# Kernel tuning notes

Hardware: AMD Instinct MI355X
Metric: run time of the kernel (lower is better)

The kernel has to match this reference:

```python
"""Hybrid interleaved decoder trunk: 4 post-norm (DeepNorm) layers alternating two token mixers.

Even layers: causal LongNet-style dilated sliding-window attention (every head evaluated under
the (window, dilation) patterns (128,1), (512,4), (2048,16), merged by softmax denominators) with ALiBi.
Odd layers: causal chunked gMLP spatial gating unit (chunks of 128, per-group 128x128 lower-triangular W_s).
Every layer: 4-head cross-attention into 256 memory tokens shares the mixer's combined input projection
and output projection; followed by a dense SwiGLU FFN.

Inputs : x (BATCH, SEQ, D_MODEL), mem (BATCH, 256, D_MODEL), per-layer weights.
Output : (BATCH, SEQ, D_MODEL).
"""
import jax, jax.numpy as jnp
from jax import lax

D_MODEL = 1024
BATCH = 32
SEQ = 2048
DEPTH = 4

N_MEM = 256
HEAD_DIM = 64
N_DIL_HEADS = 12
DIL_WIDTH = N_DIL_HEADS * HEAD_DIM
DIL_PATTERNS = ((128, 1), (512, 4), (2048, 16))
BLOCK = 128
N_SGU_GROUPS = 12
SGU_GROUP_DIM = 64
SGU_WIDTH = N_SGU_GROUPS * SGU_GROUP_DIM
CHUNK = 128
N_MEM_HEADS = 4
MEM_WIDTH = N_MEM_HEADS * HEAD_DIM
MIX_WIDTH = DIL_WIDTH + MEM_WIDTH
D_FF = ((-(-8 * D_MODEL // 3) + 255) // 256) * 256
DN_ALPHA = (2 * DEPTH) ** 0.25
DN_BETA = (8 * DEPTH) ** -0.25
N_A = (DEPTH + 1) // 2
N_B = DEPTH // 2
IN_A = 3 * DIL_WIDTH + MEM_WIDTH
IN_B = 2 * SGU_WIDTH + MEM_WIDTH
LN_EPS = 1e-5


def layer_norm(x, g, b):
    xf = x.astype(jnp.float32)
    mu = xf.mean(-1, keepdims=True)
    var = jnp.square(xf - mu).mean(-1, keepdims=True)
    y = (xf - mu) * lax.rsqrt(var + LN_EPS)
    return (y * g.astype(jnp.float32) + b.astype(jnp.float32)).astype(x.dtype)


def alibi_slopes(n):
    return jnp.exp2(-8.0 * (jnp.arange(n, dtype=jnp.float32) + 1.0) / n)


def band_pattern(q, k, v, slopes, window, dil):
    """Causal dilated band: query t attends t, t-dil, ..., t-window (keys gathered by stride).
    q,k,v: (B,S,H,Dh). Returns output (B,S,H,Dh) and log-sum-exp (B,S,H) in float32."""
    B, S, H, Dh = q.shape
    steps_max = window // dil
    L = S // dil
    n_blk = -(-L // BLOCK)
    Lp = n_blk * BLOCK
    def sub(t):
        return t.reshape(B, L, dil, H, Dh)
    qs = jnp.pad(sub(q), ((0, 0), (0, Lp - L), (0, 0), (0, 0), (0, 0)))
    qs = qs.reshape(B, n_blk, BLOCK, dil, H, Dh)
    def banded_keys(t):
        tp = jnp.pad(sub(t), ((0, 0), (BLOCK, Lp - L), (0, 0), (0, 0), (0, 0)))
        prev = tp[:, :Lp].reshape(B, n_blk, BLOCK, dil, H, Dh)
        cur = tp[:, BLOCK:].reshape(B, n_blk, BLOCK, dil, H, Dh)
        return jnp.concatenate([prev, cur], axis=2)
    kb = banded_keys(k)
    vb = banded_keys(v)
    s = jnp.einsum('bnqrhd,bnkrhd->bnrhqk', qs, kb).astype(jnp.float32) * (Dh ** -0.5)
    qi = jnp.arange(BLOCK)[:, None]
    ki = jnp.arange(2 * BLOCK)[None, :]
    steps = qi + BLOCK - ki
    key_idx = (jnp.arange(n_blk) * BLOCK)[:, None, None] - BLOCK + ki[None]
    valid = (steps >= 0) & (steps <= steps_max) & (key_idx >= 0)
    bias = -slopes[:, None, None] * (steps * dil).astype(jnp.float32)[None]
    s = s + bias[None, None, None]
    s = jnp.where(valid[None, :, None, None], s, -jnp.inf)
    m = s.max(-1, keepdims=True)
    p = jnp.exp(s - m)
    den = p.sum(-1)
    lse = m[..., 0] + jnp.log(den)
    o = jnp.einsum('bnrhqk,bnkrhd->bnqrhd', p.astype(v.dtype), vb)
    o = o / jnp.moveaxis(den, -1, 2)[..., None].astype(o.dtype)
    o = o.reshape(B, Lp, dil, H, Dh)[:, :L].reshape(B, S, H, Dh)
    lse = jnp.moveaxis(lse, -1, 2).reshape(B, Lp, dil, H)[:, :L].reshape(B, S, H)
    return o, lse


def dilated_attention(q, k, v):
    slopes = alibi_slopes(q.shape[2])
    outs, lses = [], []
    for window, dil in DIL_PATTERNS:
        o, lse = band_pattern(q, k, v, slopes, window, dil)
        outs.append(o)
        lses.append(lse)
    w = jax.nn.softmax(jnp.stack(lses, 0), axis=0).astype(q.dtype)
    return jnp.einsum('pbsh,pbshd->bshd', w, jnp.stack(outs, 0))


def causal_chunk_sgu(u, v, ln_g, ln_b, w_s, b_s):
    """u * (W_s v + b) within 128-position chunks; W_s lower-triangular per channel group."""
    B, S, _ = v.shape
    v = layer_norm(v, ln_g, ln_b)
    vc = v.reshape(B, S // CHUNK, CHUNK, N_SGU_GROUPS, SGU_GROUP_DIM)
    ws = w_s * jnp.tril(jnp.ones((CHUNK, CHUNK), w_s.dtype))
    mixed = jnp.einsum('gts,bnsgc->bntgc', ws, vc) + b_s.T[None, None, :, :, None]
    return u * mixed.reshape(B, S, SGU_WIDTH)


def memory_attention(qm, mk, mv):
    s = jnp.einsum('bshd,bmhd->bhsm', qm, mk).astype(jnp.float32) * (HEAD_DIM ** -0.5)
    p = jax.nn.softmax(s, axis=-1).astype(mv.dtype)
    return jnp.einsum('bhsm,bmhd->bshd', p, mv)


def setup_inputs(seed: int = 0) -> dict:
    key = jax.random.key(seed)
    ks = jax.random.split(key, 18)
    f32 = jnp.float32
    D = D_MODEL
    def nrm(k, shape, scale):
        return jax.random.normal(k, shape, f32) * scale
    return {
        "x": nrm(ks[0], (BATCH, SEQ, D), 1.0),
        "mem": nrm(ks[1], (BATCH, N_MEM, D), 1.0),
        "a_w_in": nrm(ks[2], (N_A, D, IN_A), D ** -0.5),
        "b_w_in": nrm(ks[3], (N_B, D, IN_B), D ** -0.5),
        "sgu_ln_g": 1.0 + nrm(ks[4], (N_B, SGU_WIDTH), 0.02),
        "sgu_ln_b": nrm(ks[5], (N_B, SGU_WIDTH), 0.02),
        "sgu_w_s": nrm(ks[6], (N_B, N_SGU_GROUPS, CHUNK, CHUNK), CHUNK ** -0.5),
        "sgu_b_s": 1.0 + nrm(ks[7], (N_B, N_SGU_GROUPS, CHUNK), 0.02),
        "w_mem_kv": nrm(ks[8], (DEPTH, D, 2 * MEM_WIDTH), D ** -0.5),
        "w_out": nrm(ks[9], (DEPTH, MIX_WIDTH, D), DN_BETA * MIX_WIDTH ** -0.5),
        "ln_mix_g": 1.0 + nrm(ks[10], (DEPTH, D), 0.02),
        "ln_mix_b": nrm(ks[11], (DEPTH, D), 0.02),
        "w_gate": nrm(ks[12], (DEPTH, D, D_FF), D ** -0.5),
        "w_up": nrm(ks[13], (DEPTH, D, D_FF), D ** -0.5),
        "w_down": nrm(ks[14], (DEPTH, D_FF, D), DN_BETA * D_FF ** -0.5),
        "ln_ffn_g": 1.0 + nrm(ks[15], (DEPTH, D), 0.02),
        "ln_ffn_b": nrm(ks[16], (DEPTH, D), 0.02),
    }


def reference(x, mem, a_w_in, b_w_in, sgu_ln_g, sgu_ln_b, sgu_w_s, sgu_b_s, w_mem_kv, w_out,
              ln_mix_g, ln_mix_b, w_gate, w_up, w_down, ln_ffn_g, ln_ffn_b):
    B, S, _ = x.shape
    for i in range(DEPTH):
        j = i // 2
        mk, mv = jnp.split(mem @ w_mem_kv[i], 2, axis=-1)
        mk = mk.reshape(B, N_MEM, N_MEM_HEADS, HEAD_DIM)
        mv = mv.reshape(B, N_MEM, N_MEM_HEADS, HEAD_DIM)
        if i % 2 == 0:
            h = x @ a_w_in[j]
            q, k, v, qm = jnp.split(h, [DIL_WIDTH, 2 * DIL_WIDTH, 3 * DIL_WIDTH], axis=-1)
            hs = (B, S, N_DIL_HEADS, HEAD_DIM)
            mix = dilated_attention(q.reshape(hs), k.reshape(hs), v.reshape(hs)).reshape(B, S, DIL_WIDTH)
        else:
            h = x @ b_w_in[j]
            u, v, qm = jnp.split(h, [SGU_WIDTH, 2 * SGU_WIDTH], axis=-1)
            mix = causal_chunk_sgu(jax.nn.gelu(u), jax.nn.gelu(v), sgu_ln_g[j], sgu_ln_b[j],
                                   sgu_w_s[j], sgu_b_s[j])
        mo = memory_attention(qm.reshape(B, S, N_MEM_HEADS, HEAD_DIM), mk, mv).reshape(B, S, MEM_WIDTH)
        y = jnp.concatenate([mix, mo], axis=-1) @ w_out[i]
        x = layer_norm(DN_ALPHA * x + y, ln_mix_g[i], ln_mix_b[i])
        f = (jax.nn.silu(x @ w_gate[i]) * (x @ w_up[i])) @ w_down[i]
        x = layer_norm(DN_ALPHA * x + f, ln_ffn_g[i], ln_ffn_b[i])
    return x
```

## Files before the change

### kernel.hip

```cpp
#include <hip/hip_runtime.h>
#include <cstdio>
#include <cstdint>
namespace pg8 {
#define PG8_LAS __attribute__((address_space(3)))
typedef unsigned short bf16_t;
typedef short bf16x8 __attribute__((ext_vector_type(8)));
typedef float f32x4 __attribute__((ext_vector_type(4)));
typedef unsigned u32x4 __attribute__((ext_vector_type(4)));
constexpr int BM = 256, BK = 64, HALF = 128, HTB = HALF * BK * 2  , STAGE_BYTES = 8 * HTB, NXCD = 8, WGM = 8;

__host__ __device__ __forceinline__ int lds_byte(int r, int c) { const int st = (r >> 4) * 2 + (c >> 5), rr = r & 15, cc = c & 31, ob = rr * 64 + cc * 2; return st * 1024 + (ob ^ (((ob >> 9) & 1) << 5)); }
__host__ __device__ __forceinline__ void stage_rc(int b, int& R, int& C) { const int st = b / 1024, sb = b % 1024, swz = sb ^ (((sb >> 9) & 1) << 5); R = (st >> 1) * 16 + swz / 64; C = (st & 1) * 32 + (swz % 64) / 2; }
__host__ __device__ __forceinline__ int perm32(int rho) { const int n = rho >> 4, i = rho & 15; return 8 * (i >> 2) + 4 * n + (i & 3); }

struct Unit { int pm, pn; };
struct Gemm { const bf16_t* A; const bf16_t* Bt; int M, N, K; };

struct StaticOrder {
    int nM, nN, nwg, G, c;
    __host__ __device__ void init(int M, int N, int G_, int c_) { nM = M / BM; nN = N / BM; nwg = nM * nN; G = G_; c = c_; }
    __host__ __device__ bool next(int i, Unit& u) const {
        const long L = (long)i * G + c; if (L >= nwg) return false;
        int wgid = (int)L; { const int q = nwg / NXCD, r = nwg % NXCD, xcd = wgid % NXCD, off = wgid / NXCD; wgid = (xcd < r ? xcd * (q + 1) : r * (q + 1) + (xcd - r) * q) + off; }
        const int nig = WGM * nN, gid = wgid / nig, fm = gid * WGM, gsz = (nM - fm) < WGM ? (nM - fm) : WGM;
// ... 74 lines not shown
#define PG8_STAGE(bufoff, gbase, voff) do { _Pragma("unroll") for (int _i = 0; _i < 2; ++_i) \
        __builtin_amdgcn_global_load_lds((const unsigned*)((const char*)(gbase) + (voff)[_i]), (PG8_LAS unsigned*)(lds + (bufoff) + ldsw + _i * 8192), 16, 0, 0); } while (0)
#define PG8_LDA(dst, b, h) do { _Pragma("unroll") for (int m = 0; m < 4; ++m) _Pragma("unroll") for (int k = 0; k < 2; ++k) dst[m][k] = *(const PG8_LAS bf16x8*)(lds + PG8_SA(b, h) + aoff + m * 2048 + k * 1024); } while (0)
#define PG8_LDB(dst, b, h) do { _Pragma("unroll") for (int n = 0; n < 2; ++n) _Pragma("unroll") for (int k = 0; k < 2; ++k) dst[n][k] = *(const PG8_LAS bf16x8*)(lds + PG8_SB(b, h) + boff + n * 2048 + k * 1024); } while (0)
#define PG8_MMA(ai, bj, At, Bt) do { __builtin_amdgcn_s_setprio(1); _Pragma("unroll") for (int m = 0; m < 4; ++m) _Pragma("unroll") for (int n = 0; n < 2; ++n) _Pragma("unroll") for (int k = 0; k < 2; ++k) \
        acc[ai][bj][m][n] = __builtin_amdgcn_mfma_f32_16x16x32_bf16(Bt[n][k], At[m][k], acc[ai][bj][m][n], 0, 0, 0); __builtin_amdgcn_s_setprio(0); } while (0)
#define PG8_WAIT_V(n) asm volatile("s_waitcnt vmcnt(" #n ")" ::: "memory")
#define PG8_WAIT_L(n) asm volatile("s_waitcnt lgkmcnt(" #n ")" ::: "memory")
#define PG8_BAR __builtin_amdgcn_s_barrier()
#define PG8_SCHED __builtin_amdgcn_sched_barrier(0)
    Unit cur, nxt; int ui = 0;
    if (!S.next(0, cur)) return;
    f32x4 acc[2][2][4][2];
#pragma unroll
    for (int a = 0; a < 2; ++a)
#pragma unroll
        for (int b = 0; b < 2; ++b)
#pragma unroll
            for (int m = 0; m < 4; ++m)
#pragma unroll
                for (int n = 0; n < 2; ++n) acc[a][b][m][n] = (f32x4){0.f, 0.f, 0.f, 0.f};
    bf16x8 At[4][2], B0[2][2], B1[2][2];
    const char* cA = (const char*)g.A + (size_t)cur.pm * tstep; const char* cB = (const char*)g.Bt + (size_t)cur.pn * tstep;
    S.a_ready(cur);
    if constexpr (SP2) {
        PG8_STAGE(PG8_SB(0, 0), cB, voffB); PG8_STAGE(PG8_SB(0, 1), cB + hstep, voffB); PG8_STAGE(PG8_SA(0, 0), cA, voffA); PG8_STAGE(PG8_SA(0, 1), cA + hstep, voffA);
        if (wr == 1) PG8_BAR;
        PG8_WAIT_V(2); PG8_BAR;
        PG8_STAGE(PG8_SB(1, 0), cB + kstep, voffB); PG8_STAGE(PG8_SA(1, 0), cA + kstep, voffA); PG8_STAGE(PG8_SB(1, 1), cB + hstep + kstep, voffB);
        PG8_WAIT_V(6); PG8_BAR;
    } else {
        PG8_STAGE(PG8_SB(0, 0), cB, voffB); PG8_STAGE(PG8_SA(0, 0), cA, voffA); PG8_STAGE(PG8_SB(0, 1), cB + hstep, voffB); PG8_STAGE(PG8_SA(0, 1), cA + hstep, voffA);
        if (wr == 1) PG8_BAR;
        PG8_WAIT_V(4); PG8_BAR;
        PG8_STAGE(PG8_SB(1, 0), cB + kstep, voffB); PG8_STAGE(PG8_SA(1, 0), cA + kstep, voffA); PG8_STAGE(PG8_SB(1, 1), cB + hstep + kstep, voffB);
        PG8_WAIT_V(6); PG8_BAR;
    }
    for (;;) {
        const bool has_next = S.next(ui + 1, nxt);
        const char* nA = has_next ? (const char*)g.A + (size_t)nxt.pm * tstep : cA; const char* nB = has_next ? (const char*)g.Bt + (size_t)nxt.pn * tstep : cB;
        for (int t = 0; t < nt; t += 2) {
            const bool last = (t == nt - 2);
            const char* a1 = cA + (size_t)(t + 1) * kstep;
            const char* a2 = last ? nA : cA + (size_t)(t + 2) * kstep; const char* b2 = last ? nB : cB + (size_t)(t + 2) * kstep;
            const char* a3 = a2 + kstep; const char* b3 = b2 + kstep;
            if (last && has_next) S.a_ready(nxt);
            if constexpr (SP2) {
            PG8_LDB(B0, 0, 0); PG8_LDB(B1, 0, 1); PG8_SCHED; PG8_LDA(At, 0, 0); PG8_STAGE(PG8_SA(1, 1), a1 + hstep, voffA);
            PG8_WAIT_V(8); PG8_WAIT_L(0); PG8_BAR; PG8_MMA(0, 0, At, B0); PG8_MMA(0, 1, At, B1); PG8_BAR; PG8_SCHED;
            PG8_LDA(At, 0, 1); PG8_STAGE(PG8_SB(0, 0), b2, voffB); PG8_STAGE(PG8_SB(0, 1), b2 + hstep, voffB); PG8_STAGE(PG8_SA(0, 0), a2, voffA);
            PG8_WAIT_V(8); PG8_WAIT_L(0); PG8_BAR; PG8_MMA(1, 0, At, B0); PG8_MMA(1, 1, At, B1); PG8_BAR; PG8_SCHED;
            PG8_LDB(B0, 1, 0); PG8_LDB(B1, 1, 1); PG8_SCHED; PG8_LDA(At, 1, 0); PG8_STAGE(PG8_SA(0, 1), a2 + hstep, voffA);
            PG8_WAIT_V(8); PG8_WAIT_L(0); PG8_BAR; PG8_MMA(0, 0, At, B0); PG8_MMA(0, 1, At, B1); PG8_BAR; PG8_SCHED;
            PG8_LDA(At, 1, 1); PG8_STAGE(PG8_SB(1, 0), b3, voffB); PG8_STAGE(PG8_SB(1, 1), b3 + hstep, voffB); PG8_STAGE(PG8_SA(1, 0), a3, voffA);
            PG8_WAIT_V(8); PG8_WAIT_L(0); PG8_BAR; PG8_MMA(1, 0, At, B0); PG8_MMA(1, 1, At, B1); PG8_BAR; PG8_SCHED;
            } else {
            PG8_LDB(B0, 0, 0); PG8_SCHED; PG8_LDA(At, 0, 0); PG8_STAGE(PG8_SA(1, 1), a1 + hstep, voffA);
            PG8_WAIT_L(8); PG8_BAR; PG8_WAIT_L(0); PG8_MMA(0, 0, At, B0); PG8_BAR; PG8_SCHED;
            PG8_LDB(B1, 0, 1); PG8_STAGE(PG8_SB(0, 0), b2, voffB);
            PG8_BAR; PG8_WAIT_L(0); PG8_MMA(0, 1, At, B1); PG8_BAR;
            PG8_LDA(At, 0, 1); PG8_STAGE(PG8_SA(0, 0), a2, voffA);
            PG8_BAR; PG8_WAIT_L(0); PG8_MMA(1, 0, At, B0); PG8_BAR; PG8_SCHED;
            PG8_STAGE(PG8_SB(0, 1), b2 + hstep, voffB);
            PG8_WAIT_V(6); PG8_BAR; PG8_MMA(1, 1, At, B1); PG8_BAR;
            PG8_LDB(B0, 1, 0); PG8_SCHED; PG8_LDA(At, 1, 0); PG8_STAGE(PG8_SA(0, 1), a2 + hstep, voffA);
            PG8_WAIT_L(8); PG8_BAR; PG8_WAIT_L(0); PG8_MMA(0, 0, At, B0); PG8_BAR; PG8_SCHED;
            PG8_LDB(B1, 1, 1); PG8_STAGE(PG8_SB(1, 0), b3, voffB);
            PG8_BAR; PG8_WAIT_L(0); PG8_MMA(0, 1, At, B1); PG8_BAR;
            PG8_LDA(At, 1, 1); PG8_STAGE(PG8_SA(1, 0), a3, voffA);
            PG8_BAR; PG8_WAIT_L(0); PG8_MMA(1, 0, At, B0); PG8_BAR; PG8_SCHED;
            PG8_STAGE(PG8_SB(1, 1), b3 + hstep, voffB);
            PG8_WAIT_V(6); PG8_BAR; PG8_MMA(1, 1, At, B1); PG8_BAR;
            }
        }
        if constexpr (ALIGN_EPI) { if (wr == 0) PG8_BAR; }
        if constexpr (!Epi::AFTER_DRAIN) { E(acc, cur, wr, wc, fr, fq); S.done(cur); }
        if (!has_next) break;
#pragma unroll
        for (int a = 0; a < 2; ++a)
#pragma unroll
            for (int b = 0; b < 2; ++b)
#pragma unroll
                for (int m = 0; m < 4; ++m)
#pragma unroll
                    for (int n = 0; n < 2; ++n) acc[a][b][m][n] = (f32x4){0.f, 0.f, 0.f, 0.f};
        cur = nxt; cA = nA; cB = nB; ++ui;
        if constexpr (ALIGN_EPI) { if (wr == 1) PG8_BAR; }
    }
    PG8_WAIT_V(0);
    if constexpr (!ALIGN_EPI) { if (wr == 0) PG8_BAR; }
    PG8_BAR;
    if constexpr (Epi::AFTER_DRAIN) { E.fused(acc, cur, wr, wc, fr, fq, lds, wid, lane); S.done(cur); }
#undef PG8_SA
#undef PG8_SB
#undef PG8_STAGE
#undef PG8_LDA
#undef PG8_LDB
#undef PG8_MMA
#undef PG8_WAIT_V
#undef PG8_WAIT_L
#undef PG8_BAR
#undef PG8_SCHED
}
}
#include <hip/hip_cooperative_groups.h>
namespace cg = cooperative_groups;
#define LAS __attribute__((address_space(3)))
typedef unsigned short bf16;
typedef float f32x4 __attribute__((ext_vector_type(4)));
typedef short bf16x8 __attribute__((ext_vector_type(8)));
typedef short s16x4 __attribute__((ext_vector_type(4)));
typedef unsigned u32x4 __attribute__((ext_vector_type(4)));
typedef unsigned u32x2 __attribute__((ext_vector_type(2)));
typedef short v4i16_t __attribute__((ext_vector_type(4)));

constexpr int NWAVES = 8, NTHR = 512;
constexpr int BATCH = 32, SEQ = 2048, D = 1024, M = BATCH * SEQ, NMEM = 256, MMEM = BATCH * NMEM;
constexpr int INA = 2560, INB = 1792, FF = 2816, FF2 = 5632, DEPTH = 4, DILW = 768;
constexpr float LN_EPS = 1e-5f, DN_ALPHA = 1.6817928305074290f  , LOG2E = 1.4426950408889634f;
constexpr size_t MiB = 1u << 20;
constexpr size_t WS_WINA = 1 * MiB;
constexpr size_t WS_WINB = WS_WINA + 10 * MiB;
constexpr size_t WS_WMKV = WS_WINB + 7 * MiB;
constexpr size_t WS_WOUT = WS_WMKV + 4 * MiB;
constexpr size_t WS_WFF = WS_WOUT + 8 * MiB;
constexpr size_t WS_WDN = WS_WFF + 44 * MiB;
constexpr size_t WS_WS = WS_WDN + 22 * MiB;
constexpr size_t WS_MEMB = WS_WS + 1 * MiB;
constexpr size_t WS_MKV = WS_MEMB + 16 * MiB;
constexpr size_t WS_XB = WS_MKV + 32 * MiB;
constexpr size_t WS_H = WS_XB + 128 * MiB;
constexpr size_t WS_MIX = WS_H + 320 * MiB;
constexpr size_t WS_PART = WS_MIX + 128 * MiB;
constexpr size_t WS_LSE = WS_PART + 192 * MiB;
constexpr size_t WS_END = WS_LSE + 9 * MiB;
static_assert(WS_H + (size_t)M * FF * 2 <= WS_PART, "HID overlay");
static_assert(WS_END <= 1024 * MiB, "ws");
constexpr int LDS_BYTES = 147456;

__device__ __forceinline__ unsigned f2bf(float f) { unsigned u = __builtin_bit_cast(unsigned, f); return (u + 0x7fffu + ((u >> 16) & 1u)) >> 16; }
__device__ __forceinline__ unsigned pk2(float lo, float hi) { return pg8::cvt_pk_bf16(lo, hi); }
__device__ __forceinline__ float bflo(unsigned w) { return __builtin_bit_cast(float, w << 16); }
__device__ __forceinline__ float bfhi(unsigned w) { return __builtin_bit_cast(float, w & 0xffff0000u); }
__device__ __forceinline__ int otid() { int t = threadIdx.x; asm volatile("" : "+v"(t)); return t; }
#define TIDS() const int tid = otid(), lane = tid & 63, wave = __builtin_amdgcn_readfirstlane(tid >> 6)
__device__ __forceinline__ float wave_sum(float v) {
#pragma unroll
    for (int o = 1; o < 64; o <<= 1) v += __shfl_xor(v, o);
    return v;
}
__device__ __forceinline__ s16x4 tr_read(const LAS unsigned char* p) { return __builtin_bit_cast(s16x4, __builtin_amdgcn_ds_read_tr16_b64_v4i16((LAS v4i16_t*)p)); }
__device__ __forceinline__ bf16x8 cat4(s16x4 a, s16x4 b) { bf16x8 r; r[0] = a[0]; r[1] = a[1]; r[2] = a[2]; r[3] = a[3]; r[4] = b[0]; r[5] = b[1]; r[6] = b[2]; r[7] = b[3]; return r; }

__device__ __forceinline__ void transpose_item(const float* W, int K, int N, bf16* dst, LAS float* scr, int k0, int n0, int lane) {
#pragma unroll 8
    for (int i = 0; i < 32; ++i) { const int kk = 2 * i + (lane >> 5); scr[kk * 33 + (lane & 31)] = W[(size_t)(k0 + kk) * N + n0 + (lane & 31)]; }
    asm volatile("s_waitcnt lgkmcnt(0)" ::: "memory");
    const int c = lane & 7;
#pragma unroll
    for (int j = 0; j < 4; ++j) { const int n = (lane >> 3) + 8 * j; const LAS float* s = scr + (8 * c) * 33 + n;
        u32x4 o; o.x = pk2(s[0 * 33], s[1 * 33]); o.y = pk2(s[2 * 33], s[3 * 33]); o.z = pk2(s[4 * 33], s[5 * 33]); o.w = pk2(s[6 * 33], s[7 * 33]);
        *(u32x4*)(dst + (size_t)n * K + k0 + 8 * c) = o; }
    asm volatile("s_waitcnt lgkmcnt(0)" ::: "memory");
}
struct Ptrs {
    const float *x, *mem, *a_w_in, *b_w_in, *sgu_g, *sgu_b, *sgu_ws, *sgu_bs, *w_mkv, *w_out, *ln1g, *ln1b, *w_gate, *w_up, *w_down, *ln2g, *ln2b;
    float* out; unsigned char* ws;
};
typedef __attribute__((address_space(4))) const unsigned char* kargp_t;
template <class T> __device__ __forceinline__ T karg(kargp_t kp, int off) { return *(const volatile __attribute__((address_space(4))) T*)(kp + off); }
#define KP(field) karg<decltype(Ptrs::field)>(kp, (int)__builtin_offsetof(Ptrs, field))
__device__ __forceinline__ void prologue(kargp_t kp, LAS unsigned char* lds, int tid, int lane, int wave) {
    LAS float* scr = (LAS float*)(lds + wave * 16384);
    const int gw = blockIdx.x * NWAVES + wave, NGW = gridDim.x * NWAVES;
    constexpr int I_A = 16 * 80, I_B = 16 * 56, I_M = 16 * 16, I_O = 16 * 32, I_G = 16 * 88, I_D = 44 * 32;
    constexpr int C_A = 2 * I_A, C_B = C_A + 2 * I_B, C_M = C_B + 4 * I_M, C_O = C_M + 4 * I_O, C_G = C_O + 8 * I_G, C_D = C_G + 4 * I_D;
    unsigned char* ws = KP(ws);
    for (int it = gw; it < C_D; it += NGW) {
        if (it < C_A) { const int j = it / I_A, r = it % I_A, kb = r / 80, nb = r % 80;
            transpose_item(KP(a_w_in) + (size_t)j * D * INA, D, INA, (bf16*)(ws + WS_WINA) + ((size_t)j * INA + 32 * nb) * D, scr, 64 * kb, 32 * nb, lane); }
        else if (it < C_B) { const int q = it - C_A, j = q / I_B, r = q % I_B, kb = r / 56, nb = r % 56;
            transpose_item(KP(b_w_in) + (size_t)j * D * INB, D, INB, (bf16*)(ws + WS_WINB) + ((size_t)j * INB + 32 * nb) * D, scr, 64 * kb, 32 * nb, lane); }
        else if (it < C_M) { const int q = it - C_B, j = q / I_M, r = q % I_M, kb = r / 16, nb = r % 16;
            transpose_item(KP(w_mkv) + (size_t)j * D * 512, D, 512, (bf16*)(ws + WS_WMKV) + ((size_t)j * 512 + 32 * nb) * D, scr, 64 * kb, 32 * nb, lane); }
        else if (it < C_O) { const int q = it - C_M, j = q / I_O, r = q % I_O, kb = r / 32, nb = r % 32;
            transpose_item(KP(w_out) + (size_t)j * D * D, D, D, (bf16*)(ws + WS_WOUT) + ((size_t)j * D + 32 * nb) * D, scr, 64 * kb, 32 * nb, lane); }
        else if (it < C_G) { const int q = it - C_O, jj = q / I_G, r = q % I_G, kb = r / 88, nb = r % 88, j = jj >> 1, up = jj & 1;
            const int n0 = 32 * nb, drow = 256 * (n0 >> 7) + (n0 & 127) + 128 * up;
            transpose_item((up ? KP(w_up) : KP(w_gate)) + (size_t)j * D * FF, D, FF, (bf16*)(ws + WS_WFF) + ((size_t)j * FF2 + drow) * D, scr, 64 * kb, n0, lane); }
        else { const int q = it - C_G, j = q / I_D, r = q % I_D, kb = r / 32, nb = r % 32;
            transpose_item(KP(w_down) + (size_t)j * FF * D, FF, D, (bf16*)(ws + WS_WDN) + ((size_t)j * D + 32 * nb) * FF, scr, 64 * kb, 32 * nb, lane); }
    }
    const size_t gt = (size_t)blockIdx.x * NTHR + tid, NGT = (size_t)gridDim.x * NTHR;
    const float* sgu_ws = KP(sgu_ws);
    for (size_t i = gt; i < (size_t)2 * 12 * 128 * 128 / 8; i += NGT) { const size_t e = i * 8; const int s0 = (int)(e & 127), t = (int)((e >> 7) & 127);
        const f32x4 a = *(const f32x4*)(sgu_ws + e), b = *(const f32x4*)(sgu_ws + e + 4); float v[8] = {a.x, a.y, a.z, a.w, b.x, b.y, b.z, b.w};
#pragma unroll
        for (int k = 0; k < 8; ++k) v[k] = (s0 + k <= t) ? v[k] : 0.f;
        u32x4 o; o.x = pk2(v[0], v[1]); o.y = pk2(v[2], v[3]); o.z = pk2(v[4], v[5]); o.w = pk2(v[6], v[7]); *(u32x4*)((bf16*)(ws + WS_WS) + e) = o; }
    const float* xin = KP(x); const float* memin = KP(mem);
    for (size_t i = gt; i < (size_t)M * D / 8; i += NGT) { const f32x4 a = *(const f32x4*)(xin + i * 8), b = *(const f32x4*)(xin + i * 8 + 4);
        u32x4 o; o.x = pk2(a.x, a.y); o.y = pk2(a.z, a.w); o.z = pk2(b.x, b.y); o.w = pk2(b.z, b.w); *(u32x4*)((bf16*)(ws + WS_XB) + i * 8) = o; }
    for (size_t i = gt; i < (size_t)MMEM * D / 8; i += NGT) { const f32x4 a = *(const f32x4*)(memin + i * 8), b = *(const f32x4*)(memin + i * 8 + 4);
        u32x4 o; o.x = pk2(a.x, a.y); o.y = pk2(a.z, a.w); o.z = pk2(b.x, b.y); o.w = pk2(b.z, b.w); *(u32x4*)((bf16*)(ws + WS_MEMB) + i * 8) = o; }
}

__device__ __forceinline__ void ln_phase(float* xio, const float* g, const float* b, bf16* xb, int lane, int wave) {
    const int gw = blockIdx.x * NWAVES + wave, NGW = gridDim.x * NWAVES;
    f32x4 gv[4], bv[4];
#pragma unroll
    for (int j = 0; j < 4; ++j) { gv[j] = *(const f32x4*)(g + 256 * j + 4 * lane); bv[j] = *(const f32x4*)(b + 256 * j + 4 * lane); }
    for (int m = gw; m < M; m += NGW) {
        float* xr = xio + (size_t)m * D + 4 * lane; f32x4 v[4]; float s = 0.f;
#pragma unroll
        for (int j = 0; j < 4; ++j) { v[j] = *(const f32x4*)(xr + 256 * j); s += (v[j].x + v[j].y) + (v[j].z + v[j].w); }
        const float mean = wave_sum(s) * (1.f / D); float s2 = 0.f;
#pragma unroll
        for (int j = 0; j < 4; ++j) { v[j] = v[j] - mean; s2 += (v[j].x * v[j].x + v[j].y * v[j].y) + (v[j].z * v[j].z + v[j].w * v[j].w); }
        const float rstd = 1.f / sqrtf(wave_sum(s2) * (1.f / D) + LN_EPS);
#pragma unroll
        for (int j = 0; j < 4; ++j) { const f32x4 y = v[j] * rstd * gv[j] + bv[j]; *(f32x4*)(xr + 256 * j) = y;
            if (xb) { u32x2 o; o.x = pk2(y.x, y.y); o.y = pk2(y.z, y.w); *(u32x2*)(xb + (size_t)m * D + 256 * j + 4 * lane) = o; } }
    }
}

constexpr int KROW = 144;
constexpr int ATT_K = 0, ATT_V = 256 * KROW;
template <int MODE>
__device__ __forceinline__ void attn_unit(LAS unsigned char* lds, const bf16* Qb, long qstride, const bf16* Kb, const bf16* Vb, long kvstride, int first_key, float slope2,
                                          bf16* Ob, long ostride, float* lse, long lsestride, int tid, int lane, int wave) {
    __syncthreads();
    {   u32x4 kq[4], vq[4];
#pragma unroll
        for (int i = 0; i < 4; ++i) { const int id = tid + NTHR * i, key = id >> 3, c = id & 7;
            if (key >= first_key) { kq[i] = *(const u32x4*)(Kb + (long)key * kvstride + c * 8); vq[i] = *(const u32x4*)(Vb + (long)key * kvstride + c * 8); } }
#pragma unroll
        for (int i = 0; i < 4; ++i) { const int id = tid + NTHR * i, key = id >> 3, c = id & 7;
            if (key >= first_key) { *(LAS u32x4*)(lds + ATT_K + key * KROW + c * 16) = kq[i]; *(LAS u32x4*)(lds + ATT_V + key * KROW + c * 16) = vq[i]; } }
    }
    const int i16 = lane & 15, quad = lane >> 4, qi = 16 * wave + i16;
    const bf16* qp = Qb + (long)qi * qstride + 8 * quad;
    const bf16x8 Q0 = *(const bf16x8*)qp, Q1 = *(const bf16x8*)(qp + 32);
    __syncthreads();
    const int kt_lo = (MODE == 0) ? ((wave > (first_key >> 4)) ? wave : (first_key >> 4)) : 0, kt_hi = (MODE == 0) ? wave + 8 : 15;
    float m_run = -1e30f, l_run = 0.f; f32x4 O[4];
#pragma unroll
    for (int dt = 0; dt < 4; ++dt) O[dt] = (f32x4){0.f, 0.f, 0.f, 0.f};
    const float scale = 0.125f * LOG2E;
    const LAS unsigned char* kbase = lds + ATT_K + i16 * KROW + 16 * quad;
    const LAS unsigned char* vbase = lds + ATT_V + (4 * quad + (i16 >> 2)) * KROW + 8 * (i16 & 3);
    for (int kp = kt_lo; kp <= kt_hi; kp += 2) {
        const int ta = kp; const bool hasb = (kp + 1 <= kt_hi); const int tb = hasb ? kp + 1 : kp;
        const bf16x8 ka0 = *(const LAS bf16x8*)(kbase + ta * 16 * KROW), ka1 = *(const LAS bf16x8*)(kbase + ta * 16 * KROW + 64);
        const bf16x8 kb0 = *(const LAS bf16x8*)(kbase + tb * 16 * KROW), kb1 = *(const LAS bf16x8*)(kbase + tb * 16 * KROW + 64);
        f32x4 sa = (f32x4){0.f, 0.f, 0.f, 0.f}, sb = (f32x4){0.f, 0.f, 0.f, 0.f};
        sa = __builtin_amdgcn_mfma_f32_16x16x32_bf16(ka0, Q0, sa, 0, 0, 0); sa = __builtin_amdgcn_mfma_f32_16x16x32_bf16(ka1, Q1, sa, 0, 0, 0);
        sb = __builtin_amdgcn_mfma_f32_16x16x32_bf16(kb0, Q0, sb, 0, 0, 0); sb = __builtin_amdgcn_mfma_f32_16x16x32_bf16(kb1, Q1, sb, 0, 0, 0);
        float s[8];
#pragma unroll
        for (int r = 0; r < 4; ++r) {
            if (MODE == 0) {
                const int sta = qi + 128 - (16 * ta + 4 * quad + r), stb = qi + 128 - (16 * tb + 4 * quad + r);
                s[r] = ((unsigned)sta <= 128u) ? sa[r] * scale - slope2 * (float)sta : -1e30f;
                s[4 + r] = (hasb && (unsigned)stb <= 128u) ? sb[r] * scale - slope2 * (float)stb : -1e30f;
            } else { s[r] = sa[r] * scale; s[4 + r] = sb[r] * scale; }
        }
        float mx = fmaxf(fmaxf(fmaxf(s[0], s[1]), fmaxf(s[2], s[3])), fmaxf(fmaxf(s[4], s[5]), fmaxf(s[6], s[7])));
        mx = fmaxf(mx, __shfl_xor(mx, 16)); mx = fmaxf(mx, __shfl_xor(mx, 32));
        const float m_new = fmaxf(m_run, mx), al = __builtin_amdgcn_exp2f(m_run - m_new);
        float p[8], ps = 0.f;
#pragma unroll
        for (int r = 0; r < 8; ++r) { p[r] = __builtin_amdgcn_exp2f(s[r] - m_new); ps += p[r]; }
        l_run = l_run * al + ps; m_run = m_new;
        bf16x8 pf; { u32x4 w; w.x = pk2(p[0], p[1]); w.y = pk2(p[2], p[3]); w.z = pk2(p[4], p[5]); w.w = pk2(p[6], p[7]); pf = __builtin_bit_cast(bf16x8, w); }
#pragma unroll
        for (int dt = 0; dt < 4; ++dt) {
            const s16x4 va = tr_read(vbase + ta * 16 * KROW + dt * 32), vb = tr_read(vbase + tb * 16 * KROW + dt * 32);
            O[dt] = O[dt] * al;
            O[dt] = __builtin_amdgcn_mfma_f32_16x16x32_bf16(cat4(va, vb), pf, O[dt], 0, 0, 0);
        }
    }
    float lt = l_run; lt += __shfl_xor(lt, 16); lt += __shfl_xor(lt, 32);
    const float inv = 1.0f / lt;
    bf16* op = Ob + (long)qi * ostride + 4 * quad;
#pragma unroll
    for (int dt = 0; dt < 4; ++dt) { u32x2 o; o.x = pk2(O[dt][0] * inv, O[dt][1] * inv); o.y = pk2(O[dt][2] * inv, O[dt][3] * inv); *(u32x2*)(op + 16 * dt) = o; }
    if (MODE == 0 && quad == 0) lse[(long)qi * lsestride] = m_run + __builtin_amdgcn_logf(lt);
}

__device__ __forceinline__ void dil_unit(int u, const bf16* H, unsigned char* ws, LAS unsigned char* lds, int tid, int lane, int wave) {
    const int j = u & 15, p = (u >> 4) % 3, bh = u / 48, h = bh % 12, b = bh / 12;
    const int lg = 2 * p, dil = 1 << lg, r = j & (dil - 1), n = j >> lg;
    const float slope = __builtin_amdgcn_exp2f(-8.0f * (float)(h + 1) / 12.0f);
    const long tok0 = (long)b * SEQ + (long)n * 128 * dil + r;
    const long ktok0 = tok0 - (long)128 * dil;
    const bf16* Qb = H + tok0 * INA + h * 64;
    const bf16* Kb = H + ktok0 * INA + DILW + h * 64;
    const bf16* Vb = H + ktok0 * INA + 2 * DILW + h * 64;
    bf16* part = (p == 0) ? (bf16*)(ws + WS_XB) : (bf16*)(ws + WS_PART) + (size_t)(p - 1) * M * DILW;
    float* lse = (float*)(ws + WS_LSE) + (size_t)p * M * 12;
    attn_unit<0>(lds, Qb, (long)dil * INA, Kb, Vb, (long)dil * INA, n == 0 ? 128 : 0, slope * (float)dil * LOG2E,
                 part + tok0 * DILW + h * 64, (long)dil * DILW, lse + tok0 * 12 + h, (long)dil * 12, tid, lane, wave);
}
__device__ __forceinline__ void mem_unit(int u, const bf16* H, int ldh, int qoff, int layer, unsigned char* ws, LAS unsigned char* lds, int tid, int lane, int wave) {
    const int hm = u & 3, qb = (u >> 2) & 15, b = u >> 6;
    const long tok0 = (long)b * SEQ + qb * 128;
    const bf16* Kb = (const bf16*)(ws + WS_MKV) + (long)b * NMEM * 2048 + layer * 512 + hm * 64;
    attn_unit<1>(lds, H + tok0 * ldh + qoff + hm * 64, ldh, Kb, Kb + 256, 2048, 0, 0.f,
                 (bf16*)(ws + WS_MIX) + tok0 * D + DILW + hm * 64, D, nullptr, 0, tid, lane, wave);
}
__device__ __forceinline__ void merge_phase(unsigned char* ws, int tid) {
    const size_t gt = (size_t)blockIdx.x * NTHR + tid, NGT = (size_t)gridDim.x * NTHR;
    const bf16* P0 = (const bf16*)(ws + WS_XB); const bf16* P1 = (const bf16*)(ws + WS_PART); const bf16* P2 = P1 + (size_t)M * DILW;
    const float* L = (const float*)(ws + WS_LSE); bf16* MIX = (bf16*)(ws + WS_MIX);
    for (size_t i = gt; i < (size_t)M * 96; i += NGT) { const size_t tok = i / 96; const int c8 = (int)(i % 96), h = c8 >> 3;
        const float l0 = L[tok * 12 + h], l1 = L[(size_t)M * 12 + tok * 12 + h], l2 = L[(size_t)2 * M * 12 + tok * 12 + h];
        const float mx = fmaxf(l0, fmaxf(l1, l2)); float w0 = __builtin_amdgcn_exp2f(l0 - mx), w1 = __builtin_amdgcn_exp2f(l1 - mx), w2 = __builtin_amdgcn_exp2f(l2 - mx);
        const float inv = 1.0f / (w0 + w1 + w2); w0 *= inv; w1 *= inv; w2 *= inv;
        const u32x4 a = *(const u32x4*)(P0 + tok * DILW + c8 * 8), b = *(const u32x4*)(P1 + tok * DILW + c8 * 8), c = *(const u32x4*)(P2 + tok * DILW + c8 * 8);
        u32x4 o;
#pragma unroll
        for (int k = 0; k < 4; ++k) { const float lo = w0 * bflo(a[k]) + w1 * bflo(b[k]) + w2 * bflo(c[k]), hi = w0 * bfhi(a[k]) + w1 * bfhi(b[k]) + w2 * bfhi(c[k]); o[k] = pk2(lo, hi); }
        *(u32x4*)(MIX + tok * D + c8 * 8) = o; }
}

constexpr int SGU_STAT = 0, SGU_VN = 1024, SGU_VNB = 128 * KROW;
__device__ __forceinline__ void sgu_unit(int u, int jl, const float* sgu_g, const float* sgu_b, const float* sgu_bs, unsigned char* ws, const bf16* H, LAS unsigned char* lds, int tid, int lane, int wave) {
    typedef float f32x2v __attribute__((ext_vector_type(2)));
    const long t0 = (long)u * 128;
    LAS f32x2v* ST = (LAS f32x2v*)(lds + SGU_STAT);
    __syncthreads();
    for (int tt = 0; tt < 16; ++tt) { const int t = 16 * wave + tt; const bf16* row = H + (t0 + t) * INB + DILW;
        const u32x4 a = *(const u32x4*)(row + 8 * lane); u32x4 b = (u32x4){0u, 0u, 0u, 0u}; if (lane < 32) b = *(const u32x4*)(row + 512 + 8 * lane);
        float s = 0.f;
#pragma unroll
        for (int k = 0; k < 4; ++k) s += bflo(a[k]) + bfhi(a[k]) + bflo(b[k]) + bfhi(b[k]);
        const float mean = wave_sum(s) * (1.f / 768.f); float q = 0.f;
#pragma unroll
        for (int k = 0; k < 4; ++k) { const float d0 = bflo(a[k]) - mean, d1 = bfhi(a[k]) - mean; q += d0 * d0 + d1 * d1; if (lane < 32) { const float d2 = bflo(b[k]) - mean, d3 = bfhi(b[k]) - mean; q += d2 * d2 + d3 * d3; } }
        const float rstd = 1.f / sqrtf(wave_sum(q) * (1.f / 768.f) + LN_EPS);
        if (lane == 0) ST[t] = (f32x2v){mean, rstd};
    }
    __syncthreads();
    const int i16 = lane & 15, quad = lane >> 4, t = 16 * wave + i16, nks = (wave >> 1) + 1;
    const float* lng = sgu_g + jl * DILW; const float* lnb = sgu_b + jl * DILW;
    for (int g = 0; g < 12; ++g) {
        LAS unsigned char* vn = lds + SGU_VN + (g & 1) * SGU_VNB;
#pragma unroll
        for (int i = 0; i < 2; ++i) { const int id = tid + NTHR * i, s = id >> 3, c = id & 7; const f32x2v st = ST[s];
            const u32x4 a = *(const u32x4*)(H + (t0 + s) * INB + DILW + g * 64 + c * 8);
            const f32x4 g0 = *(const f32x4*)(lng + g * 64 + c * 8), g1 = *(const f32x4*)(lng + g * 64 + c * 8 + 4), b0 = *(const f32x4*)(lnb + g * 64 + c * 8), b1 = *(const f32x4*)(lnb + g * 64 + c * 8 + 4);
            u32x4 o;
            o.x = pk2((bflo(a.x) - st.x) * st.y * g0.x + b0.x, (bfhi(a.x) - st.x) * st.y * g0.y + b0.y); o.y = pk2((bflo(a.y) - st.x) * st.y * g0.z + b0.z, (bfhi(a.y) - st.x) * st.y * g0.w + b0.w);
            o.z = pk2((bflo(a.z) - st.x) * st.y * g1.x + b1.x, (bfhi(a.z) - st.x) * st.y * g1.y + b1.y); o.w = pk2((bflo(a.w) - st.x) * st.y * g1.z + b1.z, (bfhi(a.w) - st.x) * st.y * g1.w + b1.w);
            *(LAS u32x4*)(vn + s * KROW + c * 16) = o; }
        __syncthreads();
        f32x4 acc[4];
#pragma unroll
        for (int ct = 0; ct < 4; ++ct) acc[ct] = (f32x4){0.f, 0.f, 0.f, 0.f};
        const bf16* wrow = (const bf16*)(ws + WS_WS) + ((size_t)(jl * 12 + g) * 128 + t) * 128 + 8 * quad;
        const LAS unsigned char* vb = vn + (8 * quad + (i16 >> 2)) * KROW + 8 * (i16 & 3);
        for (int ks = 0; ks < nks; ++ks) { const bf16x8 wf = *(const bf16x8*)(wrow + 32 * ks);
#pragma unroll
            for (int ct = 0; ct < 4; ++ct) { const s16x4 v0 = tr_read(vb + ks * 32 * KROW + ct * 32), v1 = tr_read(vb + ks * 32 * KROW + 4 * KROW + ct * 32);
                acc[ct] = __builtin_amdgcn_mfma_f32_16x16x32_bf16(cat4(v0, v1), wf, acc[ct], 0, 0, 0); } }
        const float bs = sgu_bs[(size_t)(jl * 12 + g) * 128 + t];
        const bf16* up = H + (t0 + t) * INB + g * 64 + 4 * quad; bf16* op = (bf16*)(ws + WS_MIX) + (t0 + t) * D + g * 64 + 4 * quad;
#pragma unroll
        for (int ct = 0; ct < 4; ++ct) { const u32x2 uu = *(const u32x2*)(up + 16 * ct);
            u32x2 o; o.x = pk2(bflo(uu.x) * (acc[ct][0] + bs), bfhi(uu.x) * (acc[ct][1] + bs)); o.y = pk2(bflo(uu.y) * (acc[ct][2] + bs), bfhi(uu.y) * (acc[ct][3] + bs));
            *(u32x2*)(op + 16 * ct) = o; }
    }
}

#ifndef MK_SPLIT
#define MK_SPLIT 0
#endif
__global__ void __launch_bounds__(NTHR, 2) fwd_kernel(Ptrs Pdummy, int ph_lo_, int ph_hi_) {
    extern __shared__ __attribute__((aligned(16))) unsigned char lds_raw[];
    LAS unsigned char* lds = (LAS unsigned char*)lds_raw;
    const kargp_t kp = (kargp_t)__builtin_amdgcn_kernarg_segment_ptr();
    int phase = 0;
#if MK_SPLIT
    const int ph_lo = ph_lo_, ph_hi = ph_hi_;
#define SEAM() do { ++phase; } while (0)
#define RUN (phase >= ph_lo && phase < ph_hi)
#else
    cg::grid_group grid = cg::this_grid();
#define SEAM() do { grid.sync(); } while (0)
#define RUN true
#endif
#define WSP(off) (KP(ws) + (off))
    if (RUN) { TIDS(); prologue(kp, lds, tid, lane, wave); }
    SEAM();
    if (RUN) {
        unsigned char* ws = KP(ws);
        pg8::Gemm g{(const bf16*)(ws + WS_MEMB), (const bf16*)(ws + WS_WMKV), MMEM, 2048, D}; pg8::StaticOrder S; S.init(MMEM, 2048, (int)gridDim.x, (int)blockIdx.x);
        pg8::EpiStore E{(bf16*)(ws + WS_MKV), 2048, 0};
        pg8::gemm_phase<pg8::EpiStore, pg8::StaticOrder, true, true>(lds, g, S, E);
    }
#pragma unroll 1
    for (int layer = 0; layer < DEPTH; ++layer) {
        const int jl = layer >> 1; const bool isA = (layer & 1) == 0;
        if (RUN) {
            unsigned char* ws = KP(ws); const int ldh = isA ? INA : INB;
            pg8::Gemm g{(const bf16*)(ws + WS_XB), isA ? (const bf16*)(ws + WS_WINA) + (size_t)jl * INA * D : (const bf16*)(ws + WS_WINB) + (size_t)jl * INB * D, M, ldh, D};
            pg8::StaticOrder S; S.init(M, ldh, (int)gridDim.x, (int)blockIdx.x);
            pg8::EpiStore E{(bf16*)(ws + WS_H), ldh, isA ? 0 : 6};
            pg8::gemm_phase<pg8::EpiStore, pg8::StaticOrder, true, true>(lds, g, S, E);
        }
        SEAM();
        if (isA) {
            if (RUN) {
                unsigned char* ws = KP(ws); const bf16* H = (const bf16*)(ws + WS_H);
                for (int u = blockIdx.x; u < 18432 + 2048; u += gridDim.x) { TIDS();
                    if (u < 18432) dil_unit(u, H, ws, lds, tid, lane, wave); else mem_unit(u - 18432, H, INA, 3 * DILW, layer, ws, lds, tid, lane, wave);
                }
            }
            SEAM();
            if (RUN) { TIDS(); (void)lane; (void)wave; merge_phase(KP(ws), tid); }
        } else {
            if (RUN) {
                unsigned char* ws = KP(ws); const bf16* H = (const bf16*)(ws + WS_H);
                const float* sg = KP(sgu_g); const float* sb = KP(sgu_b); const float* sbs = KP(sgu_bs);
                for (int u = blockIdx.x; u < 512 + 2048; u += gridDim.x) { TIDS();
                    if (u < 512) sgu_unit(u, jl, sg, sb, sbs, ws, H, lds, tid, lane, wave); else mem_unit(u - 512, H, INB, 2 * DILW, layer, ws, lds, tid, lane, wave);
                }
            }
        }
        SEAM();
        if (RUN) {
            __syncthreads();
            unsigned char* ws = KP(ws); float* out = KP(out); const float* base = (layer == 0) ? KP(x) : (const float*)out;
            pg8::Gemm g{(const bf16*)(ws + WS_MIX), (const bf16*)(ws + WS_WOUT) + (size_t)layer * D * D, M, D, D}; pg8::StaticOrder S; S.init(M, D, (int)gridDim.x, (int)blockIdx.x);
            pg8::EpiResid E{base, out, D, DN_ALPHA};
            pg8::gemm_phase<pg8::EpiResid, pg8::StaticOrder, true, true>(lds, g, S, E);
        }
        SEAM();
        if (RUN) { TIDS(); (void)tid; ln_phase(KP(out), KP(ln1g) + layer * D, KP(ln1b) + layer * D, (bf16*)WSP(WS_XB), lane, wave); }
        SEAM();
        if (RUN) {
            unsigned char* ws = KP(ws);
            pg8::Gemm g{(const bf16*)(ws + WS_XB), (const bf16*)(ws + WS_WFF) + (size_t)layer * FF2 * D, M, FF2, D}; pg8::StaticOrder S; S.init(M, FF2, (int)gridDim.x, (int)blockIdx.x);
            pg8::EpiSwiGLU E{(bf16*)(ws + WS_H), FF};
            pg8::gemm_phase<pg8::EpiSwiGLU, pg8::StaticOrder, true, true>(lds, g, S, E);
        }
        SEAM();
        if (RUN) {
            unsigned char* ws = KP(ws); float* out = KP(out);
            pg8::Gemm g{(const bf16*)(ws + WS_H), (const bf16*)(ws + WS_WDN) + (size_t)layer * D * FF, M, D, FF}; pg8::StaticOrder S; S.init(M, D, (int)gridDim.x, (int)blockIdx.x);
            pg8::EpiResid E{out, out, D, DN_ALPHA};
            pg8::gemm_phase<pg8::EpiResid, pg8::StaticOrder, true, true>(lds, g, S, E);
        }
        SEAM();
        if (RUN) { TIDS(); (void)tid; ln_phase(KP(out), KP(ln2g) + layer * D, KP(ln2b) + layer * D, layer + 1 < DEPTH ? (bf16*)WSP(WS_XB) : nullptr, lane, wave); }
        if (layer + 1 < DEPTH) SEAM();
    }
}

extern "C" void kernel_launch(void* const* d_in, const int* in_sizes, int n_in, void* d_out, int out_size, void* d_ws, size_t ws_size, hipStream_t stream) {
    static int grid = 0;
    if (grid == 0) {
        if (n_in != 17 || out_size != M * D || ws_size < WS_END) { fprintf(stderr, "kernel_launch: unexpected shapes (n_in %d out %d ws %zu)\n", n_in, out_size, ws_size); grid = -1; return; }
        int dev = 0, cus = 0, per_cu = 0;
        hipGetDevice(&dev); hipDeviceGetAttribute(&cus, hipDeviceAttributeMultiprocessorCount, dev);
        if (hipFuncSetAttribute((const void*)fwd_kernel, hipFuncAttributeMaxDynamicSharedMemorySize, LDS_BYTES) != hipSuccess) { fprintf(stderr, "kernel_launch: hipFuncSetAttribute failed\n"); grid = -1; return; }
        hipOccupancyMaxActiveBlocksPerMultiprocessor(&per_cu, (const void*)fwd_kernel, NTHR, LDS_BYTES);
        (void)hipGetLastError();
        if (per_cu < 1) per_cu = 1;
        grid = cus * per_cu;
        fprintf(stderr, "kernel_launch: grid %d (cus %d x %d)\n", grid, cus, per_cu);
    }
    if (grid < 0) return;
    Ptrs p{};
    p.x = (const float*)d_in[0]; p.mem = (const float*)d_in[1]; p.a_w_in = (const float*)d_in[2]; p.b_w_in = (const float*)d_in[3];
    p.sgu_g = (const float*)d_in[4]; p.sgu_b = (const float*)d_in[5]; p.sgu_ws = (const float*)d_in[6]; p.sgu_bs = (const float*)d_in[7];
    p.w_mkv = (const float*)d_in[8]; p.w_out = (const float*)d_in[9]; p.ln1g = (const float*)d_in[10]; p.ln1b = (const float*)d_in[11];
    p.w_gate = (const float*)d_in[12]; p.w_up = (const float*)d_in[13]; p.w_down = (const float*)d_in[14]; p.ln2g = (const float*)d_in[15]; p.ln2b = (const float*)d_in[16];
    p.out = (float*)d_out; p.ws = (unsigned char*)d_ws;
#if MK_SPLIT
    for (int ph = 0; ph < 64; ++ph) { int lo = ph, hi = ph + 1; hipLaunchKernelGGL(fwd_kernel, dim3(grid), dim3(NTHR), LDS_BYTES, stream, p, lo, hi); }
#else
    int lo = 0, hi = 1 << 30;
    void* args[] = {&p, &lo, &hi};
    hipError_t e = hipLaunchCooperativeKernel((const void*)fwd_kernel, dim3(grid), dim3(NTHR), args, LDS_BYTES, stream);
    if (e != hipSuccess) fprintf(stderr, "cooperative launch failed: %s (grid %d)\n", hipGetErrorString(e), grid);
#endif
}
```

Before: 9.457 ms.

## Replace cooperative grid sync with hierarchical per-XCD atomic barrier; batch LayerNorm rows

Replaces grid.sync at every phase seam with a custom two-level barrier. Blocks first arrive on a per-XCD counter, then one representative per XCD arrives on a global counter, using relaxed agent-scope atomics with s_sleep spinning and a timeout escape. The barrier words sit at the start of the workspace and are zeroed by a memset before launch. LayerNorm now handles four rows per wave at once so shuffle reductions and loads overlap. Debug knobs for repeating phases are added but default to a single pass; the risks are correctness of the hand-rolled barrier and possible overlap of the barrier words with other workspace data.

```diff
diff --git a/kernel.hip b/kernel.hip
--- a/kernel.hip
+++ b/kernel.hip
@@ -250,6 +250,74 @@
 __device__ __forceinline__ s16x4 tr_read(const LAS unsigned char* p) { return __builtin_bit_cast(s16x4, __builtin_amdgcn_ds_read_tr16_b64_v4i16((LAS v4i16_t*)p)); }
 __device__ __forceinline__ bf16x8 cat4(s16x4 a, s16x4 b) { bf16x8 r; r[0] = a[0]; r[1] = a[1]; r[2] = a[2]; r[3] = a[3]; r[4] = b[0]; r[5] = b[1]; r[6] = b[2]; r[7] = b[3]; return r; }
 
+#define XB_TMO      128
+#define XB_XCNT(j)  (256  + 64 * (j))
+#define XB_XSUB(j)  (1280 + 64 * (j))
+#define XB_XGEN(j)  (2304 + 64 * (j))
+#define XB_TOP      3328
+#define XB_TOPGEN   3392
+#define XCD_BAR_WORDS 3456
+#define XB_SPIN_CAP (1u << 18)
+
+__device__ __forceinline__ unsigned xb_ld(unsigned* p)              { return __hip_atomic_load(p, __ATOMIC_RELAXED, __HIP_MEMORY_SCOPE_AGENT); }
+__device__ __forceinline__ unsigned xb_add(unsigned* p, unsigned v) { return __hip_atomic_fetch_add(p, v, __ATOMIC_RELAXED, __HIP_MEMORY_SCOPE_AGENT); }
+__device__ __forceinline__ unsigned xb_xcc_id() { return (unsigned)__builtin_amdgcn_s_getreg((3 << 11) | 20) & 0xFu; }
+#define XB_SPIN(cond, bar) do { unsigned _sp = 0; while (cond) { __builtin_amdgcn_s_sleep(1); \
+    if ((++_sp & 255u) == 0u) { if (xb_ld(&(bar)[XB_TMO])) break; if (_sp > XB_SPIN_CAP) { atomicAdd(&(bar)[XB_TMO], 1u); break; } } } } while (0)
+
+struct XcdBarrier {
+    unsigned* bar; unsigned x;
+    volatile LAS unsigned* st;
+};
+
+__device__ __forceinline__ XcdBarrier xcd_barrier_post(unsigned* bar, volatile LAS unsigned* st) {
+    XcdBarrier b; b.bar = bar; b.x = xb_xcc_id(); b.st = st;
+    if (threadIdx.x == 0) (void)xb_add(&bar[XB_XCNT(b.x)], 1u);
+    return b;
+}
+__device__ __forceinline__ void xcd_barrier_complete(unsigned* bar, unsigned x, unsigned& nloc, unsigned& nx) {
+    const unsigned G = gridDim.x * gridDim.y * gridDim.z;
+    unsigned sum, cnt, mine, sp = 0u;
+    for (;;) {
+        sum = 0u; cnt = 0u; mine = 0u;
+#pragma unroll
+        for (unsigned j = 0; j < 16; ++j) { const unsigned c = xb_ld(&bar[XB_XCNT(j)]); sum += c; cnt += (c > 0u) ? 1u : 0u; mine = (j == x) ? c : mine; }
+        if (sum == G) break;
+        __builtin_amdgcn_s_sleep(1);
+        if ((++sp & 255u) == 0u) { if (xb_ld(&bar[XB_TMO])) break; if (sp > XB_SPIN_CAP) { atomicAdd(&bar[XB_TMO], 1u); break; } }
+    }
+    nloc = mine > 0u ? mine : 1u; nx = cnt > 0u ? cnt : 1u;
+}
+
+__device__ __forceinline__ void xcd_barrier(const XcdBarrier& b) {
+    asm volatile("s_waitcnt vmcnt(0)" ::: "memory");
+    __syncthreads();
+    if (threadIdx.x == 0) {
+        unsigned* bar = b.bar;
+        __builtin_amdgcn_s_waitcnt(0);
+        unsigned nloc = b.st[0], nx = b.st[1];
+        if (nloc == 0u) { xcd_barrier_complete(bar, b.x, nloc, nx); b.st[0] = nloc; b.st[1] = nx; }
+        const unsigned old = xb_add(&bar[XB_XSUB(b.x)], 1u);
+        const unsigned gen = old / nloc;
+        if (old + 1u == (gen + 1u) * nloc) {
+            __builtin_amdgcn_fence(__ATOMIC_RELEASE, "agent");
+            asm volatile("s_waitcnt vmcnt(0)" ::: "memory");
+            const unsigned og = xb_add(&bar[XB_TOP], 1u);
+            const unsigned tg = og / nx;
+            if (og + 1u == (tg + 1u) * nx) xb_add(&bar[XB_TOPGEN], 1u);
+            else XB_SPIN(xb_ld(&bar[XB_TOPGEN]) == tg, bar);
+            __builtin_amdgcn_fence(__ATOMIC_ACQUIRE, "agent");
+            xb_add(&bar[XB_XGEN(b.x)], 1u);
+            asm volatile("s_waitcnt vmcnt(0)" ::: "memory");
+        } else {
+            XB_SPIN(xb_ld(&bar[XB_XGEN(b.x)]) == gen, bar);
+            __builtin_amdgcn_fence(__ATOMIC_ACQUIRE, "agent");
+            asm volatile("s_waitcnt vmcnt(0)" ::: "memory");
+        }
+    }
+    __syncthreads();
+}
+
 __device__ __forceinline__ void transpose_item(const float* W, int K, int N, bf16* dst, LAS float* scr, int k0, int n0, int lane) {
 #pragma unroll 8
     for (int i = 0; i < 32; ++i) { const int kk = 2 * i + (lane >> 5); scr[kk * 33 + (lane & 31)] = W[(size_t)(k0 + kk) * N + n0 + (lane & 31)]; }
@@ -305,20 +373,36 @@
 
 __device__ __forceinline__ void ln_phase(float* xio, const float* g, const float* b, bf16* xb, int lane, int wave) {
     const int gw = blockIdx.x * NWAVES + wave, NGW = gridDim.x * NWAVES;
-    f32x4 gv[4], bv[4];
-#pragma unroll
-    for (int j = 0; j < 4; ++j) { gv[j] = *(const f32x4*)(g + 256 * j + 4 * lane); bv[j] = *(const f32x4*)(b + 256 * j + 4 * lane); }
-    for (int m = gw; m < M; m += NGW) {
-        float* xr = xio + (size_t)m * D + 4 * lane; f32x4 v[4]; float s = 0.f;
-#pragma unroll
-        for (int j = 0; j < 4; ++j) { v[j] = *(const f32x4*)(xr + 256 * j); s += (v[j].x + v[j].y) + (v[j].z + v[j].w); }
-        const float mean = wave_sum(s) * (1.f / D); float s2 = 0.f;
-#pragma unroll
-        for (int j = 0; j < 4; ++j) { v[j] = v[j] - mean; s2 += (v[j].x * v[j].x + v[j].y * v[j].y) + (v[j].z * v[j].z + v[j].w * v[j].w); }
-        const float rstd = 1.f / sqrtf(wave_sum(s2) * (1.f / D) + LN_EPS);
-#pragma unroll
-        for (int j = 0; j < 4; ++j) { const f32x4 y = v[j] * rstd * gv[j] + bv[j]; *(f32x4*)(xr + 256 * j) = y;
-            if (xb) { u32x2 o; o.x = pk2(y.x, y.y); o.y = pk2(y.z, y.w); *(u32x2*)(xb + (size_t)m * D + 256 * j + 4 * lane) = o; } }
+    constexpr int R = 4;
+    for (int m0 = gw * R; m0 < M; m0 += NGW * R) {
+        f32x4 v[R][4]; float s[R], mean[R], rstd[R];
+#pragma unroll
+        for (int r = 0; r < R; ++r) { const float* xr = xio + (size_t)(m0 + r) * D + 4 * lane;
+#pragma unroll
+            for (int j = 0; j < 4; ++j) v[r][j] = *(const f32x4*)(xr + 256 * j); }
+#pragma unroll
+        for (int r = 0; r < R; ++r) { s[r] = 0.f;
+#pragma unroll
+            for (int j = 0; j < 4; ++j) s[r] += (v[r][j].x + v[r][j].y) + (v[r][j].z + v[r][j].w); }
+#pragma unroll
+        for (int o = 1; o < 64; o <<= 1) {
+#pragma unroll
+            for (int r = 0; r < R; ++r) s[r] += __shfl_xor(s[r], o); }
+#pragma unroll
+        for (int r = 0; r < R; ++r) { mean[r] = s[r] * (1.f / D); s[r] = 0.f;
+#pragma unroll
+            for (int j = 0; j < 4; ++j) { v[r][j] = v[r][j] - mean[r]; s[r] += (v[r][j].x * v[r][j].x + v[r][j].y * v[r][j].y) + (v[r][j].z * v[r][j].z + v[r][j].w * v[r][j].w); } }
+#pragma unroll
+        for (int o = 1; o < 64; o <<= 1) {
+#pragma unroll
+            for (int r = 0; r < R; ++r) s[r] += __shfl_xor(s[r], o); }
+#pragma unroll
+        for (int r = 0; r < R; ++r) rstd[r] = 1.f / sqrtf(s[r] * (1.f / D) + LN_EPS);
+#pragma unroll
+        for (int j = 0; j < 4; ++j) { const f32x4 gv = *(const f32x4*)(g + 256 * j + 4 * lane), bv = *(const f32x4*)(b + 256 * j + 4 * lane);
+#pragma unroll
+            for (int r = 0; r < R; ++r) { const f32x4 y = v[r][j] * rstd[r] * gv + bv; *(f32x4*)(xio + (size_t)(m0 + r) * D + 256 * j + 4 * lane) = y;
+                if (xb) { u32x2 o; o.x = pk2(y.x, y.y); o.y = pk2(y.z, y.w); *(u32x2*)(xb + (size_t)(m0 + r) * D + 256 * j + 4 * lane) = o; } } }
     }
 }
 
@@ -474,6 +558,15 @@
 #ifndef MK_SPLIT
 #define MK_SPLIT 0
 #endif
+#ifndef MK_DUP_MIX
+#define MK_DUP_MIX 1
+#endif
+#ifndef MK_DUP_FF
+#define MK_DUP_FF 1
+#endif
+#ifndef MK_DUP_SYNC
+#define MK_DUP_SYNC 1
+#endif
 __global__ void __launch_bounds__(NTHR, 2) fwd_kernel(Ptrs Pdummy, int ph_lo_, int ph_hi_) {
     extern __shared__ __attribute__((aligned(16))) unsigned char lds_raw[];
     LAS unsigned char* lds = (LAS unsigned char*)lds_raw;
@@ -485,12 +578,19 @@
 #define RUN (phase >= ph_lo && phase < ph_hi)
 #else
     cg::grid_group grid = cg::this_grid();
-#define SEAM() do { grid.sync(); } while (0)
+    if (threadIdx.x < 2) ((LAS unsigned*)(lds + 131072))[threadIdx.x] = 0u;
+    __syncthreads();
+    const XcdBarrier xbar = xcd_barrier_post((unsigned*)KP(ws), (volatile LAS unsigned*)(lds + 131072));
+#define SEAM() do { for (int r_ = 0; r_ < MK_DUP_SYNC; ++r_) xcd_barrier(xbar); } while (0)
 #define RUN true
 #endif
 #define WSP(off) (KP(ws) + (off))
     if (RUN) { TIDS(); prologue(kp, lds, tid, lane, wave); }
+#if MK_SPLIT
     SEAM();
+#else
+    grid.sync();
+#endif
     if (RUN) {
         unsigned char* ws = KP(ws);
         pg8::Gemm g{(const bf16*)(ws + WS_MEMB), (const bf16*)(ws + WS_WMKV), MMEM, 2048, D}; pg8::StaticOrder S; S.init(MMEM, 2048, (int)gridDim.x, (int)blockIdx.x);
@@ -508,6 +608,8 @@
             pg8::gemm_phase<pg8::EpiStore, pg8::StaticOrder, true, true>(lds, g, S, E);
         }
         SEAM();
+        for (int rep_ = 0; rep_ < MK_DUP_MIX; ++rep_) {
+        if (rep_) SEAM();
         if (isA) {
             if (RUN) {
                 unsigned char* ws = KP(ws); const bf16* H = (const bf16*)(ws + WS_H);
@@ -526,6 +628,7 @@
                 }
             }
         }
+        }
         SEAM();
         if (RUN) {
             __syncthreads();
@@ -537,6 +640,7 @@
         SEAM();
         if (RUN) { TIDS(); (void)tid; ln_phase(KP(out), KP(ln1g) + layer * D, KP(ln1b) + layer * D, (bf16*)WSP(WS_XB), lane, wave); }
         SEAM();
+        for (int rep_ = 0; rep_ < MK_DUP_FF; ++rep_)
         if (RUN) {
             unsigned char* ws = KP(ws);
             pg8::Gemm g{(const bf16*)(ws + WS_XB), (const bf16*)(ws + WS_WFF) + (size_t)layer * FF2 * D, M, FF2, D}; pg8::StaticOrder S; S.init(M, FF2, (int)gridDim.x, (int)blockIdx.x);
@@ -580,6 +684,7 @@
     for (int ph = 0; ph < 64; ++ph) { int lo = ph, hi = ph + 1; hipLaunchKernelGGL(fwd_kernel, dim3(grid), dim3(NTHR), LDS_BYTES, stream, p, lo, hi); }
 #else
     int lo = 0, hi = 1 << 30;
+    if (hipMemsetAsync(d_ws, 0, 16384, stream) != hipSuccess) { fprintf(stderr, "kernel_launch: memset of the barrier words failed\n"); return; }
     void* args[] = {&p, &lo, &hi};
     hipError_t e = hipLaunchCooperativeKernel((const void*)fwd_kernel, dim3(grid), dim3(NTHR), args, LDS_BYTES, stream);
     if (e != hipSuccess) fprintf(stderr, "cooperative launch failed: %s (grid %d)\n", hipGetErrorString(e), grid);
```

Result: faster. 8.955 ms (-5.3%).
